# Kernel optimization log

Measured on AMD Instinct MI355X. Metric: run time of the kernel, lower is better.

Reference implementation:

```python
"""Hybrid streaming-encoder trunk: 4 interleaved residual layers.

Layer i uses token mixer (i mod 2):
  0 -> chunked spatial-gating MLP (gMLP SGU, 128-position causal blocks, 16 channel groups)
  1 -> RWKV-7 time mixing (token shift, data-dependent decay, generalized delta-rule state)
Every layer is followed by a gated ConvFFN channel mixer (causal depthwise conv, width 3).
Pre-RMSNorm before every sub-layer, plain residual adds, one final RMSNorm.

Input  x: (BATCH, SEQ, D_MODEL) float32
Output  : (BATCH, SEQ, D_MODEL)
"""
import jax, jax.numpy as jnp
from jax import lax

D_MODEL = 1024
BATCH = 8
SEQ = 4096
DEPTH = 4

CHUNK = 64
N_MIXERS = 2
N_A_LAYERS = (DEPTH + 1) // 2
N_B_LAYERS = DEPTH // 2

SGU_CHUNK = 2 * CHUNK
SGU_HALF = D_MODEL
SGU_GROUPS = 16
SGU_GROUP_DIM = SGU_HALF // SGU_GROUPS

RWKV_HEAD_DIM = 64
RWKV_HEADS = D_MODEL // RWKV_HEAD_DIM
DECAY_LORA = 64
AAA_LORA = 64
GATE_LORA = 160
GN_EPS = 64e-5
N_SHIFT_MIX = 6

FFN_DIM = 2816
CONV_WIDTH = 3
RMS_EPS = 1e-6


def rms_norm(x, g):
    xf = x.astype(jnp.float32)
    y = xf * lax.rsqrt(jnp.mean(xf * xf, axis=-1, keepdims=True) + RMS_EPS)
    return (y * g.astype(jnp.float32)).astype(x.dtype)


def sgu_mixer(h, w_in, b_in, g_v, w_s, b_s, w_out):
    """gMLP spatial gating: out = (u * (W_s v + b)) W_out, W_s lower-triangular per 128-block."""
    B, S, _ = h.shape
    z = jax.nn.gelu(h @ w_in + b_in, approximate=False)
    u, v = jnp.split(z, 2, axis=-1)
    v = rms_norm(v, g_v)
    n_blk = S // SGU_CHUNK
    v = v.reshape(B, n_blk, SGU_CHUNK, SGU_GROUPS, SGU_GROUP_DIM)
    causal = jnp.tril(jnp.ones((SGU_CHUNK, SGU_CHUNK), dtype=bool))
    w_causal = jnp.where(causal[None], w_s, 0)
    v = jnp.einsum('gts,bnsgc->bntgc', w_causal, v) + b_s.T[None, None, :, :, None]
    y = u * v.reshape(B, S, SGU_HALF)
    return y @ w_out


def token_shift(x):
    return jnp.pad(x, ((0, 0), (1, 0), (0, 0)))[:, :-1]


def wkv7_scan(r, w, k, v, a, b):
    """S_t = S_{t-1} diag(w_t) + (S_{t-1} a_t) b_t^T + v_t k_t^T ; y_t = S_t r_t.
    All inputs (B,S,H,N) float32; state (B,H,N_v,N_k)."""
    B, S, H, N = r.shape

    def step(state, inp):
        r_t, w_t, k_t, v_t, a_t, b_t = inp
        sa = jnp.einsum('bhvk,bhk->bhv', state, a_t)
        state = (state * w_t[:, :, None, :]
                 + sa[..., None] * b_t[:, :, None, :]
                 + v_t[..., None] * k_t[:, :, None, :])
        y_t = jnp.einsum('bhvk,bhk->bhv', state, r_t)
        return state, y_t

    xs = tuple(jnp.swapaxes(t, 0, 1) for t in (r, w, k, v, a, b))
    s0 = jnp.zeros((B, H, N, N), jnp.float32)
    _, ys = lax.scan(step, s0, xs)
    return jnp.swapaxes(ys, 0, 1)


def rwkv7_mixer(h, mu, w_r, w_k, w_v, w_o, w0, w1, w2, a0, a1, a2,
                g1, g2, k_k, k_a, r_k, ln_w, ln_b):
    B, S, D = h.shape
    H, N = RWKV_HEADS, RWKV_HEAD_DIM
    f32 = jnp.float32
    xx = token_shift(h) - h
    xr = h + xx * mu[0]
    xw = h + xx * mu[1]
    xk = h + xx * mu[2]
    xv = h + xx * mu[3]
    xa = h + xx * mu[4]
    xg = h + xx * mu[5]
    r = xr @ w_r
    k = xk @ w_k
    v = xv @ w_v
    w = -jax.nn.softplus(-(w0 + jnp.tanh(xw @ w1) @ w2)) - 0.5
    a = jax.nn.sigmoid(a0 + (xa @ a1) @ a2)
    g = jax.nn.sigmoid(xg @ g1) @ g2

    def heads(t):
        return t.reshape(B, S, H, N).astype(f32)

    kk = heads(k * k_k)
    kk = kk * lax.rsqrt(jnp.maximum(jnp.sum(kk * kk, -1, keepdims=True), 1e-24))
    k = k * (1 + (a - 1) * k_a)
    r_h, k_h, v_h, a_h = heads(r), heads(k), heads(v), heads(a)
    decay = jnp.exp(-jnp.exp(heads(w)))
    y = wkv7_scan(r_h, decay, k_h, v_h, -kk, kk * a_h)
    mean = jnp.mean(y, -1, keepdims=True)
    var = jnp.mean(jnp.square(y - mean), -1, keepdims=True)
    y = ((y - mean) * lax.rsqrt(var + GN_EPS)).reshape(B, S, D)
    y = y * ln_w.astype(f32) + ln_b.astype(f32)
    bonus = jnp.sum(r_h * k_h * r_k.astype(f32), -1, keepdims=True) * v_h
    y = (y + bonus.reshape(B, S, D)).astype(h.dtype)
    return (y * g) @ w_o


def conv_ffn(h, w_up, conv_w, conv_b, w_down):
    """Gated MLP with causal depthwise conv (width 3) between up-projection and activation."""
    S = h.shape[1]
    z = h @ w_up
    zp = jnp.pad(z, ((0, 0), (CONV_WIDTH - 1, 0), (0, 0)))
    z = sum(zp[:, j:j + S] * conv_w[j] for j in range(CONV_WIDTH)) + conv_b
    gate, val = jnp.split(z, 2, axis=-1)
    return (jax.nn.silu(gate) * val) @ w_down


def setup_inputs(seed: int = 0) -> dict:
    key = jax.random.key(seed)
    ks = iter(jax.random.split(key, 40))
    f32 = jnp.float32

    def nrm(shape, scale):
        return jax.random.normal(next(ks), shape, f32) * scale

    def gain(shape):
        return 1.0 + 0.05 * jax.random.normal(next(ks), shape, f32)

    D, NA, NB = D_MODEL, N_A_LAYERS, N_B_LAYERS
    H2, F2 = 2 * SGU_HALF, 2 * FFN_DIM
    return {
        "x": nrm((BATCH, SEQ, D), 1.0),
        "norm_mix_g": gain((DEPTH, D)),
        "norm_ffn_g": gain((DEPTH, D)),
        "norm_final_g": gain((D,)),
        "sgu_w_in": nrm((NA, D, H2), D ** -0.5),
        "sgu_b_in": nrm((NA, H2), 0.02),
        "sgu_g_v": gain((NA, SGU_HALF)),
        "sgu_w_s": nrm((NA, SGU_GROUPS, SGU_CHUNK, SGU_CHUNK), 0.5 * SGU_CHUNK ** -0.5),
        "sgu_b_s": gain((NA, SGU_GROUPS, SGU_CHUNK)),
        "sgu_w_out": nrm((NA, SGU_HALF, D), SGU_HALF ** -0.5),
        "rwkv_mu": jax.random.uniform(next(ks), (NB, N_SHIFT_MIX, D), f32),
        "rwkv_w_r": nrm((NB, D, D), D ** -0.5),
        "rwkv_w_k": nrm((NB, D, D), D ** -0.5),
        "rwkv_w_v": nrm((NB, D, D), D ** -0.5),
        "rwkv_w_o": nrm((NB, D, D), D ** -0.5),
        "rwkv_w0": jax.random.uniform(next(ks), (NB, D), f32, minval=-6.0, maxval=-1.0),
        "rwkv_w1": nrm((NB, D, DECAY_LORA), 0.1 * D ** -0.5),
        "rwkv_w2": nrm((NB, DECAY_LORA, D), 0.1 * DECAY_LORA ** -0.5),
        "rwkv_a0": nrm((NB, D), 0.1),
        "rwkv_a1": nrm((NB, D, AAA_LORA), 0.1 * D ** -0.5),
        "rwkv_a2": nrm((NB, AAA_LORA, D), 0.1 * AAA_LORA ** -0.5),
        "rwkv_g1": nrm((NB, D, GATE_LORA), D ** -0.5),
        "rwkv_g2": nrm((NB, GATE_LORA, D), GATE_LORA ** -0.5),
        "rwkv_k_k": 0.85 + 0.05 * jax.random.normal(next(ks), (NB, D), f32),
        "rwkv_k_a": gain((NB, D)),
        "rwkv_r_k": nrm((NB, RWKV_HEADS, RWKV_HEAD_DIM), 0.1),
        "rwkv_ln_w": gain((NB, D)),
        "rwkv_ln_b": nrm((NB, D), 0.02),
        "ffn_w_up": nrm((DEPTH, D, F2), D ** -0.5),
        "ffn_conv_w": nrm((DEPTH, CONV_WIDTH, F2), CONV_WIDTH ** -0.5),
        "ffn_conv_b": nrm((DEPTH, F2), 0.02),
        "ffn_w_down": nrm((DEPTH, FFN_DIM, D), FFN_DIM ** -0.5),
    }


def reference(x, norm_mix_g, norm_ffn_g, norm_final_g,
              sgu_w_in, sgu_b_in, sgu_g_v, sgu_w_s, sgu_b_s, sgu_w_out,
              rwkv_mu, rwkv_w_r, rwkv_w_k, rwkv_w_v, rwkv_w_o,
              rwkv_w0, rwkv_w1, rwkv_w2, rwkv_a0, rwkv_a1, rwkv_a2,
              rwkv_g1, rwkv_g2, rwkv_k_k, rwkv_k_a, rwkv_r_k, rwkv_ln_w, rwkv_ln_b,
              ffn_w_up, ffn_conv_w, ffn_conv_b, ffn_w_down):
    h = x
    for i in range(DEPTH):
        hn = rms_norm(h, norm_mix_g[i])
        j = i // N_MIXERS
        if i % N_MIXERS == 0:
            h = h + sgu_mixer(hn, sgu_w_in[j], sgu_b_in[j], sgu_g_v[j],
                              sgu_w_s[j], sgu_b_s[j], sgu_w_out[j])
        else:
            h = h + rwkv7_mixer(hn, rwkv_mu[j], rwkv_w_r[j], rwkv_w_k[j], rwkv_w_v[j], rwkv_w_o[j],
                                rwkv_w0[j], rwkv_w1[j], rwkv_w2[j],
                                rwkv_a0[j], rwkv_a1[j], rwkv_a2[j],
                                rwkv_g1[j], rwkv_g2[j], rwkv_k_k[j], rwkv_k_a[j], rwkv_r_k[j],
                                rwkv_ln_w[j], rwkv_ln_b[j])
        h = h + conv_ffn(rms_norm(h, norm_ffn_g[i]), ffn_w_up[i], ffn_conv_w[i],
                         ffn_conv_b[i], ffn_w_down[i])
    return rms_norm(h, norm_final_g)
```

## Files before the change

kernel.hip:

```cpp
#include <hip/hip_runtime.h>
#include <hip/hip_cooperative_groups.h>
#include <cstdio>
#include <cstdint>
#include <cmath>
namespace cg = cooperative_groups;
#ifndef MK_PROBE
#define MK_PROBE 0
#endif
#ifndef MK_PROBE_SEL
#define MK_PROBE_SEL 0
#endif
#ifndef MK_PROBE_MODE
#define MK_PROBE_MODE 1
#endif
namespace pg8 {
#define PG8_LAS __attribute__((address_space(3)))
typedef unsigned short bf16_t;
typedef short bf16x8 __attribute__((ext_vector_type(8)));
typedef float f32x4 __attribute__((ext_vector_type(4)));
typedef float f32x2 __attribute__((ext_vector_type(2)));
typedef unsigned u32x4 __attribute__((ext_vector_type(4)));
typedef unsigned u32x2 __attribute__((ext_vector_type(2)));
constexpr int BM = 256, BK = 64, HALF = 128, HTB = HALF * BK * 2  , STAGE_BYTES = 8 * HTB, NXCD = 8, WGM = 8;

__host__ __device__ __forceinline__ int lds_byte(int r, int c) { const int st = (r >> 4) * 2 + (c >> 5), rr = r & 15, cc = c & 31, ob = rr * 64 + cc * 2; return st * 1024 + (ob ^ (((ob >> 9) & 1) << 5)); }
__host__ __device__ __forceinline__ void stage_rc(int b, int& R, int& C) { const int st = b / 1024, sb = b % 1024, swz = sb ^ (((sb >> 9) & 1) << 5); R = (st >> 1) * 16 + swz / 64; C = (st & 1) * 32 + (swz % 64) / 2; }
__host__ __device__ __forceinline__ int perm32(int rho) { const int n = rho >> 4, i = rho & 15; return 8 * (i >> 2) + 4 * n + (i & 3); }

struct Unit { int pm, pn; };
struct Gemm { const bf16_t* A; const bf16_t* Bt; int M, N, K, lda; };

struct StaticOrder {
    int nM, nN, nwg, G, c;
    __host__ __device__ void init(int nM_, int N, int G_, int c_) { nM = nM_; nN = N / BM; nwg = nM * nN; G = G_; c = c_; }
    __host__ __device__ bool next(int i, Unit& u) const {
        const long L = (long)i * G + c; if (L >= nwg) return false;
        int wgid = (int)L; { const int q = nwg / NXCD, r = nwg % NXCD, xcd = wgid % NXCD, off = wgid / NXCD; wgid = (xcd < r ? xcd * (q + 1) : r * (q + 1) + (xcd - r) * q) + off; }
        const int nig = WGM * nN, gid = wgid / nig, fm = gid * WGM, gsz = (nM - fm) < WGM ? (nM - fm) : WGM;
        u.pm = fm + ((wgid % nig) % gsz); u.pn = (wgid % nig) / gsz; return true;
    }
};

__device__ __forceinline__ unsigned cvt_pk_bf16(float lo, float hi) { unsigned r; asm volatile("v_cvt_pk_bf16_f32 %0, %1, %2" : "=v"(r) : "v"(lo), "v"(hi)); return r; }
__device__ __forceinline__ f32x2 gelu_pk(f32x2 v) {
    const f32x2 av = __builtin_elementwise_abs(v), d = av * 0.2316418882f + 1.0f;
    f32x2 t; t.x = __builtin_amdgcn_rcpf(d.x); t.y = __builtin_amdgcn_rcpf(d.y);
    f32x2 q = t * 0.5307027145f + (-0.7265760135f); q = q * t + 0.7107068705f; q = q * t + (-0.142248368f); q = q * t + 0.127414796f; q = q * t;
    const f32x2 s = (v * v) * (-0.72134752044f);
    f32x2 e; e.x = __builtin_amdgcn_exp2f(s.x); e.y = __builtin_amdgcn_exp2f(s.y);
    const f32x2 m = v * (q * e), r = v - m;
    f32x2 o; o.x = v.x < 0.f ? m.x : r.x; o.y = v.y < 0.f ? m.y : r.y; return o;
}

template <class Epi, class Sched, int AMAP, bool KDBL, bool ALIGN_EPI>
__device__ __forceinline__ void gemm_phase(PG8_LAS unsigned char* lds, const int tid, const Gemm g, const Sched& S, const Epi& E) {
    const int wid = __builtin_amdgcn_readfirstlane(tid >> 6), lane = tid & 63, wr = wid >> 2, wc = wid & 3, fr = lane & 15, fq = lane >> 4;
    const int K = g.K, nt = K / BK, lda = g.lda;
    unsigned voffA[2], voffB[2];
#pragma unroll
    for (int i = 0; i < 2; ++i) { int R, C; stage_rc(tid * 16 + i * 8192, R, C); const int Rb = Epi::PERM ? ((R & ~31) + perm32(R & 31)) : R;
        const int Ra = (AMAP == 2) ? (R - 2 * (R >> 6)) : R;
        voffA[i] = (unsigned)(Ra * lda + C) * 2u; voffB[i] = (unsigned)(Rb * K + C) * 2u; }
    const size_t kstep = (size_t)(BK * 2);
    const size_t hstepA = (size_t)((AMAP == 2) ? 124 : HALF) * lda * 2;
    const size_t hstepB = (size_t)HALF * K * 2;
    const size_t tstepB = 2 * hstepB;
    const size_t rowA = (size_t)lda * 2;
    const unsigned ldsw = (unsigned)wid * 1024u;
    const int aoff = lds_byte(wr * 64 + fr, fq * 8), boff = lds_byte(wc * 32 + fr, fq * 8);
#define PG8_ABASE(pm) ((const char*)g.A + (AMAP == 1 ? (size_t)(((pm) >> 4) * 4104 + 8 + ((pm) & 15) * 256) * rowA : (AMAP == 2 ? (size_t)(pm) * 248 * rowA : (size_t)(pm) * 256 * rowA)))
#define PG8_KA(base, t) (KDBL ? ((base) + (size_t)((t) & 15) * kstep - (size_t)((t) >> 4) * rowA) : ((base) + (size_t)(t) * kstep))
#define PG8_SA(b, h) (((b) * 2 + (h)) * HTB)
#define PG8_SB(b, h) ((4 + (b) * 2 + (h)) * HTB)
#define PG8_STAGE(bufoff, gbase, voff) do { _Pragma("unroll") for (int _i = 0; _i < 2; ++_i) \
        __builtin_amdgcn_global_load_lds((const unsigned*)((const char*)(gbase) + (voff)[_i]), (PG8_LAS unsigned*)(lds + (bufoff) + ldsw + _i * 8192), 16, 0, 0); } while (0)
#define PG8_LDA(dst, b, h) do { _Pragma("unroll") for (int m = 0; m < 4; ++m) _Pragma("unroll") for (int k = 0; k < 2; ++k) dst[m][k] = *(const PG8_LAS bf16x8*)(lds + PG8_SA(b, h) + aoff + m * 2048 + k * 1024); } while (0)
#define PG8_LDB(dst, b, h) do { _Pragma("unroll") for (int n = 0; n < 2; ++n) _Pragma("unroll") for (int k = 0; k < 2; ++k) dst[n][k] = *(const PG8_LAS bf16x8*)(lds + PG8_SB(b, h) + boff + n * 2048 + k * 1024); } while (0)
#define PG8_MMA(ai, bj, At, Bt) do { __builtin_amdgcn_s_setprio(1); _Pragma("unroll") for (int m = 0; m < 4; ++m) _Pragma("unroll") for (int n = 0; n < 2; ++n) _Pragma("unroll") for (int k = 0; k < 2; ++k) \
        acc[ai][bj][m][n] = __builtin_amdgcn_mfma_f32_16x16x32_bf16(Bt[n][k], At[m][k], acc[ai][bj][m][n], 0, 0, 0); __builtin_amdgcn_s_setprio(0); } while (0)
#define PG8_WAIT_V(n) asm volatile("s_waitcnt vmcnt(" #n ")" ::: "memory")
#define PG8_WAIT_L(n) asm volatile("s_waitcnt lgkmcnt(" #n ")" ::: "memory")
#define PG8_BAR __builtin_amdgcn_s_barrier()
#define PG8_SCHED __builtin_amdgcn_sched_barrier(0)
    Unit cur, nxt; int ui = 0;
    if (!S.next(0, cur)) return;
    f32x4 acc[2][2][4][2];
#pragma unroll
    for (int a = 0; a < 2; ++a)
#pragma unroll
        for (int b = 0; b < 2; ++b)
#pragma unroll
            for (int m = 0; m < 4; ++m)
#pragma unroll
                for (int n = 0; n < 2; ++n) acc[a][b][m][n] = (f32x4){0.f, 0.f, 0.f, 0.f};
    bf16x8 At[4][2], B0[2][2], B1[2][2];
    const char* cA = PG8_ABASE(cur.pm); const char* cB = (const char*)g.Bt + (size_t)cur.pn * tstepB;
    {
        const char* cA1 = PG8_KA(cA, 1);
        PG8_STAGE(PG8_SB(0, 0), cB, voffB); PG8_STAGE(PG8_SB(0, 1), cB + hstepB, voffB); PG8_STAGE(PG8_SA(0, 0), cA, voffA); PG8_STAGE(PG8_SA(0, 1), cA + hstepA, voffA);
        if (wr == 1) PG8_BAR;
        PG8_WAIT_V(2); PG8_BAR;
        PG8_STAGE(PG8_SB(1, 0), cB + kstep, voffB); PG8_STAGE(PG8_SA(1, 0), cA1, voffA); PG8_STAGE(PG8_SB(1, 1), cB + hstepB + kstep, voffB);
        PG8_WAIT_V(6); PG8_BAR;
    }
    for (;;) {
        const bool has_next = S.next(ui + 1, nxt);
        const char* nA = has_next ? PG8_ABASE(nxt.pm) : cA; const char* nB = has_next ? (const char*)g.Bt + (size_t)nxt.pn * tstepB : cB;
        for (int t = 0; t < nt; t += 2) {
            const bool last = (t == nt - 2);
            const char* a1 = PG8_KA(cA, t + 1);
            const char* a2 = last ? nA : PG8_KA(cA, t + 2); const char* b2 = last ? nB : cB + (size_t)(t + 2) * kstep;
            const char* a3 = last ? PG8_KA(nA, 1) : PG8_KA(cA, t + 3); const char* b3 = b2 + kstep;
            PG8_LDB(B0, 0, 0); PG8_LDB(B1, 0, 1); PG8_SCHED; PG8_LDA(At, 0, 0); PG8_STAGE(PG8_SA(1, 1), a1 + hstepA, voffA);
            PG8_WAIT_V(8); PG8_WAIT_L(0); PG8_BAR; PG8_MMA(0, 0, At, B0); PG8_MMA(0, 1, At, B1); PG8_BAR; PG8_SCHED;
            PG8_LDA(At, 0, 1); PG8_STAGE(PG8_SB(0, 0), b2, voffB); PG8_STAGE(PG8_SB(0, 1), b2 + hstepB, voffB); PG8_STAGE(PG8_SA(0, 0), a2, voffA);
            PG8_WAIT_V(8); PG8_WAIT_L(0); PG8_BAR; PG8_MMA(1, 0, At, B0); PG8_MMA(1, 1, At, B1); PG8_BAR; PG8_SCHED;
            PG8_LDB(B0, 1, 0); PG8_LDB(B1, 1, 1); PG8_SCHED; PG8_LDA(At, 1, 0); PG8_STAGE(PG8_SA(0, 1), a2 + hstepA, voffA);
            PG8_WAIT_V(8); PG8_WAIT_L(0); PG8_BAR; PG8_MMA(0, 0, At, B0); PG8_MMA(0, 1, At, B1); PG8_BAR; PG8_SCHED;
            PG8_LDA(At, 1, 1); PG8_STAGE(PG8_SB(1, 0), b3, voffB); PG8_STAGE(PG8_SB(1, 1), b3 + hstepB, voffB); PG8_STAGE(PG8_SA(1, 0), a3, voffA);
            PG8_WAIT_V(8); PG8_WAIT_L(0); PG8_BAR; PG8_MMA(1, 0, At, B0); PG8_MMA(1, 1, At, B1); PG8_BAR; PG8_SCHED;
        }
        if constexpr (ALIGN_EPI) { if (wr == 0) PG8_BAR; }
        E(acc, cur, wr, wc, fr, fq);
        if (!has_next) break;
#pragma unroll
        for (int a = 0; a < 2; ++a)
#pragma unroll
            for (int b = 0; b < 2; ++b)
#pragma unroll
                for (int m = 0; m < 4; ++m)
// ... 168 lines not shown
            { const int g0 = u.pm * 248 - 2 + 62 * (2 * ai + wr);
              const bool seqstart = ((g0 + 63) & (SEQ - 1)) < 65 || g0 < 0;
#pragma unroll
              for (int m = 0; m < 4; ++m) tt[m] = seqstart ? ((gbase + 16 * m) & (SEQ - 1)) : 2; }
#pragma unroll
            for (int n = 0; n < 2; ++n) {
                conv4(acc[ai][0][0][n], acc[ai][0][1][n], acc[ai][0][2][n], acc[ai][0][3][n], rs, tt, cw + f0 + 4 * n, cb + f0 + 4 * n, fr);
                asm volatile("" ::: "memory");
                conv4(acc[ai][1][0][n], acc[ai][1][1][n], acc[ai][1][2][n], acc[ai][1][3][n], rs, tt, cw + FF + f0 + 4 * n, cb + FF + f0 + 4 * n, fr);
                asm volatile("" ::: "memory");
#pragma unroll
                for (int m = 0; m < 4; ++m) { const int g = gbase + 16 * m;
                    if ((m > 0 || fr >= 2) && g < M) { const f32x4 gt = acc[ai][0][m][n], vl = acc[ai][1][m][n]; f32x4 o;
#pragma unroll
                        for (int e = 0; e < 4; ++e) o[e] = gt[e] * sigmoidf_(gt[e]) * vl[e];
                        u32x2 w; w.x = cvt_pk_bf16(o[0], o[1]); w.y = cvt_pk_bf16(o[2], o[3]);
                        *(u32x2*)(ACT + (size_t)g * FF + f0 + 4 * n) = w; } }
            }
        }
    }
};
struct EpiRkv {
    static constexpr bool PERM = true;
    bf16_t* R; bf16_t* WA; bf16_t* GL;
    __device__ __forceinline__ void operator()(const f32x4 (&acc)[2][2][4][2], const Unit& u, int wr, int wc, int fr, int fq) const {
        const int mode = u.pn < 12 ? 0 : (u.pn == 12 ? 1 : 2);
        bf16_t* base; int ldc, colt;
        if (mode == 0) { base = R + (size_t)(u.pn >> 2) * ((size_t)M * D); ldc = D; colt = (u.pn & 3) * 256 + wc * 32 + 8 * fq; }
        else if (mode == 1) { base = WA; ldc = 128; colt = wc * 32 + 8 * fq; }
        else { base = GL; ldc = 256; colt = wc * 32 + 8 * fq; }
#pragma unroll
        for (int ai = 0; ai < 2; ++ai)
#pragma unroll
            for (int m = 0; m < 4; ++m) { const int row = u.pm * 256 + ai * 128 + wr * 64 + m * 16 + fr;
                bf16_t* rowp = base + (size_t)row * ldc + colt;
#pragma unroll
                for (int bj = 0; bj < 2; ++bj) { f32x4 v0 = acc[ai][bj][m][0], v1 = acc[ai][bj][m][1];
                    if (mode == 1) { if (bj == 1) continue;
                        if (wc < 2) {
#pragma unroll
                            for (int e = 0; e < 4; ++e) { v0[e] = tanhf(v0[e]); v1[e] = tanhf(v1[e]); } } }
                    else if (mode == 2) {
#pragma unroll
                        for (int e = 0; e < 4; ++e) { v0[e] = sigmoidf_(v0[e]); v1[e] = sigmoidf_(v1[e]); } }
                    u32x4 w; w.x = cvt_pk_bf16(v0[0], v0[1]); w.y = cvt_pk_bf16(v0[2], v0[3]); w.z = cvt_pk_bf16(v1[0], v1[1]); w.w = cvt_pk_bf16(v1[2], v1[3]);
                    *(u32x4*)(rowp + bj * 128) = w; } }
    }
};

typedef const __attribute__((address_space(4))) Args* CA;
struct Ctx { LAS unsigned char* lds; int tid, lane, wave, G, bid; };

__device__ __forceinline__ void conv_mat(const Ctx& c, const float* src, int ldsrc, int K, int N, int Kp, int Np, bf16_t* dst, int ldd, int n_off, int k_off, const float* sc, int mode, int rot) {
    LAS float* tile = (LAS float*)c.lds;
    const int nnb = Np / 64, nit = (Kp / 64) * nnb; const int start = (c.bid + c.G - (rot % c.G)) % c.G;
    for (int it = start; it < nit; it += c.G) {
        const int kb = it / nnb, nb = it % nnb, k0 = kb * 64, n0 = nb * 64;
// ... 9 lines not shown
    }
}

__device__ __forceinline__ void phase_static_weights(const Ctx& c, CA a, int j);
__device__ __forceinline__ void phase_prologue(const Ctx& c, CA a) {
    float* ss = (float*)(a->ws + WS_PA);
    const int gw = c.bid * 8 + c.wave, NGW = c.G * 8;
    bf16_t* hb = (bf16_t*)(a->ws + WS_A);
    for (int m = gw; m < M; m += NGW) {
        const f32x4* xr = (const f32x4*)(a->in[I_X] + (size_t)m * D) + c.lane; u32x2* br = (u32x2*)(hb + (size_t)m * D) + c.lane;
        float s = 0.f;
#pragma unroll
        for (int j = 0; j < 4; ++j) { const f32x4 v = xr[64 * j]; s += (v.x * v.x + v.y * v.y) + (v.z * v.z + v.w * v.w); u32x2 w; w.x = cvt_pk_bf16(v.x, v.y); w.y = cvt_pk_bf16(v.z, v.w); br[64 * j] = w; }
        s = wave_sum(s); if (c.lane < 16) ss[(size_t)m * 16 + c.lane] = c.lane == 0 ? s : 0.f;
    }
    phase_static_weights(c, a, 0);
}
__device__ __forceinline__ void phase_static_weights(const Ctx& c, CA a, int j) {
    int rot = 0;
    {
        unsigned char* wj = a->ws + WS_WSTAT + (size_t)j * WJ_STRIDE;
        conv_mat(c, a->in[I_SWIN] + (size_t)j * D * 2048, 2048, D, 2048, D, 2048, (bf16_t*)(wj + WJ_IN), D, 0, 0, a->in[I_NMIX] + (size_t)(2 * j) * D, 1, rot); rot += 512;
        conv_mat(c, a->in[I_SWOUT] + (size_t)j * D * D, D, D, D, D, D, (bf16_t*)(wj + WJ_OUT), D, 0, 0, nullptr, 0, rot); rot += 256;
        const float* mu = a->in[I_MU] + (size_t)j * 6 * D; bf16_t* rkv = (bf16_t*)(wj + WJ_RKV);
#define CONV_BIG(IDX, Q, MUB) do { conv_mat(c, a->in[IDX] + (size_t)j * D * D, D, D, D, D, D, rkv, 2048, (Q) * 1024, 0, mu + (MUB) * D, 2, rot); rot += 256; \
            conv_mat(c, a->in[IDX] + (size_t)j * D * D, D, D, D, D, D, rkv, 2048, (Q) * 1024, 1024, mu + (MUB) * D, 1, rot); rot += 256; } while (0)
        CONV_BIG(I_WR, 0, 0); CONV_BIG(I_WK, 1, 2); CONV_BIG(I_WV, 2, 3);
#undef CONV_BIG
        conv_mat(c, a->in[I_W1] + (size_t)j * D * 64, 64, D, 64, D, 64, rkv, 2048, 3072, 0, mu + 1 * D, 2, rot); rot += 16;
        conv_mat(c, a->in[I_W1] + (size_t)j * D * 64, 64, D, 64, D, 64, rkv, 2048, 3072, 1024, mu + 1 * D, 1, rot); rot += 16;
        conv_mat(c, a->in[I_A1] + (size_t)j * D * 64, 64, D, 64, D, 64, rkv, 2048, 3136, 0, mu + 4 * D, 2, rot); rot += 16;
        conv_mat(c, a->in[I_A1] + (size_t)j * D * 64, 64, D, 64, D, 64, rkv, 2048, 3136, 1024, mu + 4 * D, 1, rot); rot += 16;
        conv_mat(c, nullptr, 0, 0, 0, 2048, 128, rkv, 2048, 3200, 0, nullptr, 0, rot); rot += 64;
        conv_mat(c, a->in[I_G1] + (size_t)j * D * 160, 160, D, 160, D, 256, rkv, 2048, 3328, 0, mu + 5 * D, 2, rot); rot += 64;
        conv_mat(c, a->in[I_G1] + (size_t)j * D * 160, 160, D, 160, D, 256, rkv, 2048, 3328, 1024, mu + 5 * D, 1, rot); rot += 64;
        bf16_t* l2wa = (bf16_t*)(wj + WJ_L2WA);
        conv_mat(c, a->in[I_W2] + (size_t)j * 64 * D, D, 64, D, 64, D, l2wa, 128, 0, 0, nullptr, 0, rot); rot += 16;
        conv_mat(c, nullptr, 0, 0, 0, 64, D, l2wa, 128, 0, 64, nullptr, 0, rot); rot += 16;
        conv_mat(c, nullptr, 0, 0, 0, 64, D, l2wa, 128, 1024, 0, nullptr, 0, rot); rot += 16;
        conv_mat(c, a->in[I_A2] + (size_t)j * 64 * D, D, 64, D, 64, D, l2wa, 128, 1024, 64, nullptr, 0, rot); rot += 16;
        conv_mat(c, a->in[I_G2] + (size_t)j * 160 * D, D, 160, D, 256, D, (bf16_t*)(wj + WJ_L2G), 256, 0, 0, nullptr, 0, rot); rot += 64;
        conv_mat(c, a->in[I_WO] + (size_t)j * D * D, D, D, D, D, D, (bf16_t*)(wj + WJ_O), D, 0, 0, nullptr, 0, rot); rot += 256;
    }
}
__device__ __forceinline__ void phase_ffn_weights(const Ctx& c, CA a, int layer) {
    for (int pn = 0; pn < FF / 128; ++pn) {
        conv_mat(c, a->in[I_FUP] + (size_t)layer * D * FF2 + pn * 128, FF2, D, 128, D, 128, (bf16_t*)(a->ws + WS_WFFN), D, pn * 256, 0, a->in[I_NFFN] + (size_t)layer * D, 1, pn * 64);
        conv_mat(c, a->in[I_FUP] + (size_t)layer * D * FF2 + FF + pn * 128, FF2, D, 128, D, 128, (bf16_t*)(a->ws + WS_WFFN), D, pn * 256 + 128, 0, a->in[I_NFFN] + (size_t)layer * D, 1, pn * 64 + 32);
    }
// ... 53 lines not shown
    const bf16_t* Z = (const bf16_t*)(a->ws + P_Z); bf16_t* ACT = (bf16_t*)(a->ws + P_ACT) + (size_t)half * (M / 2) * FF;
    const float* cw = a->in[I_FCW] + (size_t)layer * 3 * FF2; const float* cb = a->in[I_FCB] + (size_t)layer * FF2;
    const int gt = c.bid * 512 + c.tid, NT = c.G * 512;
    for (int idx = gt; idx < (M / 2) * (FF / 8); idx += NT) {
        const int ml = idx / (FF / 8), f = (idx % (FF / 8)) * 8, t = ml & (SEQ - 1);
        float gsum[8], vsum[8];
#pragma unroll
        for (int e = 0; e < 8; ++e) { gsum[e] = cb[f + e]; vsum[e] = cb[FF + f + e]; }
#pragma unroll
        for (int jj = 0; jj < 3; ++jj) { const int dt = 2 - jj; if (t - dt < 0) continue;
            const u32x4 zg = *(const u32x4*)(Z + (size_t)(ml - dt) * FF2 + f), zv = *(const u32x4*)(Z + (size_t)(ml - dt) * FF2 + FF + f);
            const float* wg = cw + (size_t)jj * FF2 + f; const float* wv = wg + FF;
            const unsigned zgw[4] = {zg.x, zg.y, zg.z, zg.w}, zvw[4] = {zv.x, zv.y, zv.z, zv.w};
#pragma unroll
            for (int e = 0; e < 4; ++e) { gsum[2 * e] += wg[2 * e] * bflo(zgw[e]); gsum[2 * e + 1] += wg[2 * e + 1] * bfhi(zgw[e]); vsum[2 * e] += wv[2 * e] * bflo(zvw[e]); vsum[2 * e + 1] += wv[2 * e + 1] * bfhi(zvw[e]); } }
        float o[8];
#pragma unroll
        for (int e = 0; e < 8; ++e) o[e] = gsum[e] * sigmoidf_(gsum[e]) * vsum[e];
        u32x4 w; w.x = cvt_pk_bf16(o[0], o[1]); w.y = cvt_pk_bf16(o[2], o[3]); w.z = cvt_pk_bf16(o[4], o[5]); w.w = cvt_pk_bf16(o[6], o[7]);
        *(u32x4*)(ACT + (size_t)ml * FF + f) = w;
    }
}

__device__ __forceinline__ void phase_rwkv_prep(const Ctx& c, CA a, int layer) {
    const float* ss = (const float*)(a->ws + WS_PA); const float* g = a->in[I_NMIX] + (size_t)layer * D;
    bf16_t* hn = (bf16_t*)(a->ws + WS_A);
    const int gw = c.bid * 8 + c.wave, NGW = c.G * 8;
    f32x4 gg[4];
#pragma unroll
    for (int j = 0; j < 4; ++j) gg[j] = *((const f32x4*)g + c.lane + 64 * j);
    for (int m = gw; m < M; m += NGW) {
        const float rs = row_rstd(ss, m);
        const f32x4* hr = (const f32x4*)(a->out + (size_t)m * D) + c.lane; const int prow = (m >> 12) * SEQP + PADR + (m & (SEQ - 1));
        u32x2* br = (u32x2*)(hn + (size_t)prow * D) + c.lane;
#pragma unroll
        for (int j = 0; j < 4; ++j) { const f32x4 v = hr[64 * j] * rs * gg[j]; u32x2 w; w.x = cvt_pk_bf16(v.x, v.y); w.y = cvt_pk_bf16(v.z, v.w); br[64 * j] = w; }
    }
    for (int r = gw; r < BATCH * PADR; r += NGW) { const int prow = (r / PADR) * SEQP + (r % PADR); u32x2* br = (u32x2*)(hn + (size_t)prow * D) + c.lane;
#pragma unroll
        for (int j = 0; j < 4; ++j) br[64 * j] = (u32x2){0u, 0u}; }
}

__device__ __forceinline__ f32x4 bf4(u32x2 w) { return (f32x4){bflo(w.x), bfhi(w.x), bflo(w.y), bfhi(w.y)}; }
__device__ __forceinline__ float hsum4(f32x4 p) { return (p.x + p.y) + (p.z + p.w); }
__device__ __forceinline__ float sum16(float v) { v = sum8(v); v += dpp_f<0x140>(v); return v; }
__device__ __forceinline__ f32x4 bf4lo(u32x4 w) { return (f32x4){bflo(w.x), bfhi(w.x), bflo(w.y), bfhi(w.y)}; }
__device__ __forceinline__ f32x4 bf4hi(u32x4 w) { return (f32x4){bflo(w.z), bfhi(w.z), bflo(w.w), bfhi(w.w)}; }
__device__ __forceinline__ void phase_scan(const Ctx& c, CA a, int j, int rp_out) {
    constexpr int CH = 32, NCH = SEQ / CH, VSZ = CH * 64, YSZ = CH * 32;
    LAS float* BIG = (LAS float*)c.lds; LAS float* VB = BIG + 2 * 5 * VSZ; LAS float* YB = VB + 4 * VSZ; LAS float* BON = YB + 3 * YSZ;
    bf16_t* R = (bf16_t*)(a->ws + P_R); const bf16_t* Kb = (const bf16_t*)(a->ws + P_K); const bf16_t* Vb = (const bf16_t*)(a->ws + P_V);
    const bf16_t* LWb = (const bf16_t*)(a->ws + P_LW); const bf16_t* LAb = (const bf16_t*)(a->ws + P_LA); const bf16_t* Gb = (const bf16_t*)(a->ws + WS_A);
    if (c.G != 256) return;
    const int unit = c.bid, b = unit >> 5, hh = (unit >> 1) & 15, half = unit & 1;
    unsigned long long* slot_own = (unsigned long long*)(a->ws + WS_XS) + (size_t)(j * 256 + unit) * 256; const unsigned long long* slot_par = (const unsigned long long*)(a->ws + WS_XS) + (size_t)(j * 256 + (unit ^ 1)) * 256;
    const bool cons = c.tid < 256;
    __syncthreads();
    if (cons) {
        const int rp = c.tid >> 3, q = c.tid & 7, row = 32 * half + rp;
        f32x4 S0 = (f32x4){0.f, 0.f, 0.f, 0.f}, S1 = S0;
        __builtin_amdgcn_s_setprio(2);
// ... 155 lines not shown
        if (old + 1u == (gen + 1u) * nloc) {
            __builtin_amdgcn_fence(__ATOMIC_RELEASE, "agent");
            asm volatile("s_waitcnt vmcnt(0)" ::: "memory");
            const unsigned og = xb_add(&bar[XB_TOP], 1u);
            const unsigned tg = og / nx;
            if (og + 1u == (tg + 1u) * nx) xb_add(&bar[XB_TOPGEN], 1u);
            else XB_SPIN(xb_ld(&bar[XB_TOPGEN]) == tg, bar);
            __builtin_amdgcn_fence(__ATOMIC_ACQUIRE, "agent");
            xb_add(&bar[XB_XGEN(b.x)], 1u);
            asm volatile("s_waitcnt vmcnt(0)" ::: "memory");
        } else {
            XB_SPIN(xb_ld(&bar[XB_XGEN(b.x)]) == gen, bar);
            __builtin_amdgcn_fence(__ATOMIC_ACQUIRE, "agent");
            asm volatile("s_waitcnt vmcnt(0)" ::: "memory");
        }
    }
    __syncthreads();
}

constexpr int SLOTS = 11, NPH = 2 + 4 * SLOTS;
__host__ __device__ inline bool phase_active(int p) {
    if (p == 0 || p == NPH - 1) return true;
    const int i = (p - 1) / SLOTS, s = (p - 1) % SLOTS;
    if (s >= 5) return s == 6 || s == 10;
    return (i & 1) ? true : (s < 3);
}

__global__ void __launch_bounds__(512, 2) mk_fwd(Args a_) {
    extern __shared__ __attribute__((aligned(16))) unsigned char lds_raw[];
    int tid_ = threadIdx.x, bid_ = blockIdx.x, G_ = gridDim.x;
    volatile LAS unsigned* xst = (volatile LAS unsigned*)((LAS unsigned char*)lds_raw + 131072 + 64);
    if (tid_ < 2) xst[tid_] = 0u;
    __syncthreads();
    const XcdBarrier xbar = xcd_barrier_post((unsigned*)(a_.ws + WS_CTL), xst);
    CA a = (CA)__builtin_amdgcn_kernarg_segment_ptr();
    const int ph_lo = a_.ph_lo, ph_hi = a_.ph_hi;
    for (int p = ph_lo; p < ph_hi; ++p) {
        if (!phase_active(p)) continue;
        const int PL = (p - 1) / SLOTS, PS = (p - 1) % SLOTS; (void)PL; (void)PS;
        const int nrep = (MK_PROBE && p < NPH - 1 && (MK_PROBE_SEL)) ? 2 : 1;
        for (int rp = 0; rp < nrep; ++rp) {
        if (rp) cg::this_grid().sync();
        asm volatile("" : "+s"(a), "+s"(bid_), "+s"(G_)); asm volatile("" : "+v"(tid_));
        Ctx c; c.lds = (LAS unsigned char*)lds_raw; c.tid = tid_; c.lane = c.tid & 63; c.wave = __builtin_amdgcn_readfirstlane(c.tid >> 6); c.G = G_; c.bid = bid_;
        bf16_t* regA = (bf16_t*)(a->ws + WS_A);
        if (p == 0) phase_prologue(c, a);
        else if (p == NPH - 1) phase_final(c, a);
        else {
            const int layer = (p - 1) / SLOTS, s = (p - 1) % SLOTS, j = layer >> 1;
            unsigned char* wj = a->ws + WS_WSTAT + (size_t)j * WJ_STRIDE;
            float* ss_mix = (float*)(a->ws + WS_PA); float* ss_ffn = (float*)(a->ws + WS_PB); float* ss_next = ss_mix;
            if (s < 5 && !(layer & 1)) {
                if (s == 0) {
                    pg8::Gemm g{regA, (const bf16_t*)(wj + WJ_IN), M, 2048, D, D}; pg8::StaticOrder S; S.init(M / 256, 2048, c.G, c.bid);
                    EpiSguIn E{(bf16_t*)(a->ws + P_U), (bf16_t*)(a->ws + P_SV), ss_mix, a->in[I_SBIN] + (size_t)j * 2048, (float*)(a->ws + WS_PV)};
                    pg8::gemm_phase<EpiSguIn, pg8::StaticOrder, 0, false, true>(c.lds, c.tid, g, S, E);
                } else if (s == 1) { phase_ffn_weights(c, a, layer); phase_sgu_spatial(c, a, j, rp); }
                else {
                    pg8::Gemm g{(const bf16_t*)(a->ws + P_U), (const bf16_t*)(wj + WJ_OUT), M, D, D, D}; pg8::StaticOrder S; S.init(M / 256, D, c.G, c.bid);
                    EpiResid E{layer == 0 ? a->in[I_X] : (const float*)a->out, a->out, regA, ss_ffn};
                    pg8::gemm_phase<EpiResid, pg8::StaticOrder, 0, false, true>(c.lds, c.tid, g, S, E);
                }
            } else if (s < 5) {
                if (s == 0) { phase_rwkv_prep(c, a, layer); phase_ffn_weights(c, a, layer); if (layer == 1) phase_static_weights(c, a, 1); }
                else if (s == 1) {
                    pg8::Gemm g{regA, (const bf16_t*)(wj + WJ_RKV), M, 3584, 2048, D}; pg8::StaticOrder S; S.init(M / 256, 3584, c.G, c.bid);
                    EpiRkv E{(bf16_t*)(a->ws + P_R), (bf16_t*)(a->ws + P_WA), (bf16_t*)(a->ws + P_GL)};
                    pg8::gemm_phase<EpiRkv, pg8::StaticOrder, 1, true, true>(c.lds, c.tid, g, S, E);
                } else if (s == 2) {
                    { int kq = 128; asm volatile("" : "+s"(kq)); pg8::Gemm g{(const bf16_t*)(a->ws + P_WA), (const bf16_t*)(wj + WJ_L2WA), M, 2048, kq, kq}; pg8::StaticOrder S; S.init(M / 256, 2048, c.G, c.bid);
                      EpiStore<false> E{(bf16_t*)(a->ws + P_LW), D, 2, (size_t)M * D, nullptr};
                      pg8::gemm_phase<EpiStore<false>, pg8::StaticOrder, 0, false, true>(c.lds, c.tid, g, S, E); }
                    asm volatile("" : "+s"(a), "+s"(c.bid), "+s"(c.G), "+s"(wj)); asm volatile("" : "+v"(c.tid));
                    { int kq = 256; asm volatile("" : "+s"(kq)); pg8::Gemm g{(const bf16_t*)(a->ws + P_GL), (const bf16_t*)(wj + WJ_L2G), M, D, kq, kq}; pg8::StaticOrder S; S.init(M / 256, D, c.G, c.bid);
                      EpiStore<false> E{regA, D, 2, 0, nullptr};
                      pg8::gemm_phase<EpiStore<false>, pg8::StaticOrder, 0, false, true>(c.lds, c.tid, g, S, E); }
                } else if (s == 3) phase_scan(c, a, j, 0);
                else {
                    pg8::Gemm g{(const bf16_t*)(a->ws + P_R), (const bf16_t*)(wj + WJ_O), M, D, D, D}; pg8::StaticOrder S; S.init(M / 256, D, c.G, c.bid);
                    EpiResid E{a->out, a->out, regA, ss_ffn};
                    pg8::gemm_phase<EpiResid, pg8::StaticOrder, 0, false, true>(c.lds, c.tid, g, S, E);
                }
            }
            else if (s == 6) {
                pg8::Gemm g{regA - 2 * D, (const bf16_t*)(a->ws + WS_WFFN), M, FF2, D, D}; pg8::StaticOrder S; S.init(133, FF2, c.G, c.bid);
                EpiFfnUp E{(bf16_t*)(a->ws + P_ACT), ss_ffn, a->in[I_FCW] + (size_t)layer * 3 * FF2, a->in[I_FCB] + (size_t)layer * FF2};
                pg8::gemm_phase<EpiFfnUp, pg8::StaticOrder, 2, false, true>(c.lds, c.tid, g, S, E);
            }
            else {
                pg8::Gemm g{(const bf16_t*)(a->ws + P_ACT), (const bf16_t*)(a->ws + WS_WDOWN), M, D, FF, FF}; pg8::StaticOrder S; S.init(M / 256, D, c.G, c.bid);
                EpiResid E{a->out, a->out, layer == 1 ? regA : (bf16_t*)nullptr, ss_next};
                pg8::gemm_phase<EpiResid, pg8::StaticOrder, 0, false, true>(c.lds, c.tid, g, S, E);
            }
        }
        }
        if (p + 1 < ph_hi) { if (p == 0) cg::this_grid().sync(); else xcd_barrier(xbar); }
    }
}

constexpr int LDS_BYTES = 147456;
#ifndef MK_ONE_LAUNCH
#define MK_ONE_LAUNCH 1
#endif
extern "C" void kernel_launch(void* const* d_in, const int* in_sizes, int n_in, void* d_out, int out_size, void* d_ws, size_t ws_size, hipStream_t stream) {
    static int grid = 0;
    if (grid == 0) {
        if (n_in != 32 || out_size != M * D || ws_size < WS_END) { fprintf(stderr, "kernel_launch: unexpected shapes (n_in %d out %d ws %zu, need %zu)\n", n_in, out_size, ws_size, (size_t)WS_END); grid = -1; return; }
        int dev = 0, cus = 0, per_cu = 0;
        (void)hipGetDevice(&dev); (void)hipDeviceGetAttribute(&cus, hipDeviceAttributeMultiprocessorCount, dev);
        if (hipFuncSetAttribute((const void*)mk_fwd, hipFuncAttributeMaxDynamicSharedMemorySize, LDS_BYTES) != hipSuccess) { fprintf(stderr, "kernel_launch: hipFuncSetAttribute failed\n"); grid = -1; return; }
        (void)hipOccupancyMaxActiveBlocksPerMultiprocessor(&per_cu, (const void*)mk_fwd, 512, LDS_BYTES);
        if (per_cu < 1) per_cu = 1;
        grid = cus * 1;
// ... 17 lines not shown
```

Baseline: 6.768 ms.

## Precompute token-shift mixes for RWKV projections instead of doubled-K GEMM

The fused r/k/v projection used to run a K=2048 GEMM over [x, x_prev] with the mu-scaled weights stacked, so the token-shift mix was folded into the weights. Now the prep phase writes the three mixed activations (r, k, v) explicitly, in two halves of M. The r/k/v GEMM then runs with K=1024 against plain converted weights through a new A-addressing mode, and only the small LoRA part keeps the doubled-K path. The intent is to halve the FLOPs of the largest RWKV GEMM. In exchange it writes and reads three extra activation tensors and adds more phases and grid barriers.

```diff
diff --git a/kernel.hip b/kernel.hip
--- a/kernel.hip
+++ b/kernel.hip
@@ -28,7 +28,7 @@
 __host__ __device__ __forceinline__ int perm32(int rho) { const int n = rho >> 4, i = rho & 15; return 8 * (i >> 2) + 4 * n + (i & 3); }
 
 struct Unit { int pm, pn; };
-struct Gemm { const bf16_t* A; const bf16_t* Bt; int M, N, K, lda; };
+struct Gemm { const bf16_t* A; const bf16_t* Bt; int M, N, K, lda; size_t astride; };
 
 struct StaticOrder {
     int nM, nN, nwg, G, c;
@@ -68,7 +68,7 @@
     const size_t rowA = (size_t)lda * 2;
     const unsigned ldsw = (unsigned)wid * 1024u;
     const int aoff = lds_byte(wr * 64 + fr, fq * 8), boff = lds_byte(wc * 32 + fr, fq * 8);
-#define PG8_ABASE(pm) ((const char*)g.A + (AMAP == 1 ? (size_t)(((pm) >> 4) * 4104 + 8 + ((pm) & 15) * 256) * rowA : (AMAP == 2 ? (size_t)(pm) * 248 * rowA : (size_t)(pm) * 256 * rowA)))
+#define PG8_ABASE(pm, pn) ((const char*)g.A + (AMAP == 3 ? (size_t)((pn) >> 2) * g.astride + (size_t)(pm) * 256 * rowA : AMAP == 1 ? (size_t)(((pm) >> 4) * 4104 + 8 + ((pm) & 15) * 256) * rowA : (AMAP == 2 ? (size_t)(pm) * 248 * rowA : (size_t)(pm) * 256 * rowA)))
 #define PG8_KA(base, t) (KDBL ? ((base) + (size_t)((t) & 15) * kstep - (size_t)((t) >> 4) * rowA) : ((base) + (size_t)(t) * kstep))
 #define PG8_SA(b, h) (((b) * 2 + (h)) * HTB)
 #define PG8_SB(b, h) ((4 + (b) * 2 + (h)) * HTB)
@@ -94,7 +94,7 @@
 #pragma unroll
                 for (int n = 0; n < 2; ++n) acc[a][b][m][n] = (f32x4){0.f, 0.f, 0.f, 0.f};
     bf16x8 At[4][2], B0[2][2], B1[2][2];
-    const char* cA = PG8_ABASE(cur.pm); const char* cB = (const char*)g.Bt + (size_t)cur.pn * tstepB;
+    const char* cA = PG8_ABASE(cur.pm, cur.pn); const char* cB = (const char*)g.Bt + (size_t)cur.pn * tstepB;
     {
         const char* cA1 = PG8_KA(cA, 1);
         PG8_STAGE(PG8_SB(0, 0), cB, voffB); PG8_STAGE(PG8_SB(0, 1), cB + hstepB, voffB); PG8_STAGE(PG8_SA(0, 0), cA, voffA); PG8_STAGE(PG8_SA(0, 1), cA + hstepA, voffA);
@@ -105,7 +105,7 @@
     }
     for (;;) {
         const bool has_next = S.next(ui + 1, nxt);
-        const char* nA = has_next ? PG8_ABASE(nxt.pm) : cA; const char* nB = has_next ? (const char*)g.Bt + (size_t)nxt.pn * tstepB : cB;
+        const char* nA = has_next ? PG8_ABASE(nxt.pm, nxt.pn) : cA; const char* nB = has_next ? (const char*)g.Bt + (size_t)nxt.pn * tstepB : cB;
         for (int t = 0; t < nt; t += 2) {
             const bool last = (t == nt - 2);
             const char* a1 = PG8_KA(cA, t + 1);
@@ -320,17 +320,17 @@
 };
 struct EpiRkv {
     static constexpr bool PERM = true;
-    bf16_t* R; bf16_t* WA; bf16_t* GL;
+    bf16_t* R; bf16_t* WA; bf16_t* GL; int row_off, pn_off;
     __device__ __forceinline__ void operator()(const f32x4 (&acc)[2][2][4][2], const Unit& u, int wr, int wc, int fr, int fq) const {
-        const int mode = u.pn < 12 ? 0 : (u.pn == 12 ? 1 : 2);
+        const int pne = u.pn + pn_off; const int mode = pne < 12 ? 0 : (pne == 12 ? 1 : 2);
         bf16_t* base; int ldc, colt;
-        if (mode == 0) { base = R + (size_t)(u.pn >> 2) * ((size_t)M * D); ldc = D; colt = (u.pn & 3) * 256 + wc * 32 + 8 * fq; }
+        if (mode == 0) { base = R + (size_t)(pne >> 2) * ((size_t)M * D); ldc = D; colt = (pne & 3) * 256 + wc * 32 + 8 * fq; }
         else if (mode == 1) { base = WA; ldc = 128; colt = wc * 32 + 8 * fq; }
         else { base = GL; ldc = 256; colt = wc * 32 + 8 * fq; }
 #pragma unroll
         for (int ai = 0; ai < 2; ++ai)
 #pragma unroll
-            for (int m = 0; m < 4; ++m) { const int row = u.pm * 256 + ai * 128 + wr * 64 + m * 16 + fr;
+            for (int m = 0; m < 4; ++m) { const int row = row_off + u.pm * 256 + ai * 128 + wr * 64 + m * 16 + fr;
                 bf16_t* rowp = base + (size_t)row * ldc + colt;
 #pragma unroll
                 for (int bj = 0; bj < 2; ++bj) { f32x4 v0 = acc[ai][bj][m][0], v1 = acc[ai][bj][m][1];
@@ -386,9 +386,8 @@
         unsigned char* wj = a->ws + WS_WSTAT + (size_t)j * WJ_STRIDE;
         conv_mat(c, a->in[I_SWIN] + (size_t)j * D * 2048, 2048, D, 2048, D, 2048, (bf16_t*)(wj + WJ_IN), D, 0, 0, a->in[I_NMIX] + (size_t)(2 * j) * D, 1, rot); rot += 512;
         conv_mat(c, a->in[I_SWOUT] + (size_t)j * D * D, D, D, D, D, D, (bf16_t*)(wj + WJ_OUT), D, 0, 0, nullptr, 0, rot); rot += 256;
-        const float* mu = a->in[I_MU] + (size_t)j * 6 * D; bf16_t* rkv = (bf16_t*)(wj + WJ_RKV);
-#define CONV_BIG(IDX, Q, MUB) do { conv_mat(c, a->in[IDX] + (size_t)j * D * D, D, D, D, D, D, rkv, 2048, (Q) * 1024, 0, mu + (MUB) * D, 2, rot); rot += 256; \
-            conv_mat(c, a->in[IDX] + (size_t)j * D * D, D, D, D, D, D, rkv, 2048, (Q) * 1024, 1024, mu + (MUB) * D, 1, rot); rot += 256; } while (0)
+        const float* mu = a->in[I_MU] + (size_t)j * 6 * D; bf16_t* rkv3 = (bf16_t*)(wj + WJ_RKV); bf16_t* rkv = (bf16_t*)(wj + WJ_RKV + 6 * MiB) - (size_t)3072 * 2048;
+#define CONV_BIG(IDX, Q, MUB) do { conv_mat(c, a->in[IDX] + (size_t)j * D * D, D, D, D, D, D, rkv3, 1024, (Q) * 1024, 0, nullptr, 0, rot); rot += 256; } while (0)
         CONV_BIG(I_WR, 0, 0); CONV_BIG(I_WK, 1, 2); CONV_BIG(I_WV, 2, 3);
 #undef CONV_BIG
         conv_mat(c, a->in[I_W1] + (size_t)j * D * 64, 64, D, 64, D, 64, rkv, 2048, 3072, 0, mu + 1 * D, 2, rot); rot += 16;
@@ -488,21 +487,35 @@
     }
 }
 
-__device__ __forceinline__ void phase_rwkv_prep(const Ctx& c, CA a, int layer) {
-    const float* ss = (const float*)(a->ws + WS_PA); const float* g = a->in[I_NMIX] + (size_t)layer * D;
-    bf16_t* hn = (bf16_t*)(a->ws + WS_A);
+__device__ __forceinline__ void phase_rwkv_prep(const Ctx& c, CA a, int layer, int mode) {
+    const float* ss = (const float*)(a->ws + WS_PA); const float* g = a->in[I_NMIX] + (size_t)layer * D; const float* mu = a->in[I_MU] + (size_t)(layer >> 1) * 6 * D;
+    bf16_t* hn = (bf16_t*)(a->ws + WS_A); bf16_t* X = (bf16_t*)(a->ws + P_LW);
     const int gw = c.bid * 8 + c.wave, NGW = c.G * 8;
-    f32x4 gg[4];
-#pragma unroll
-    for (int j = 0; j < 4; ++j) gg[j] = *((const f32x4*)g + c.lane + 64 * j);
-    for (int m = gw; m < M; m += NGW) {
-        const float rs = row_rstd(ss, m);
-        const f32x4* hr = (const f32x4*)(a->out + (size_t)m * D) + c.lane; const int prow = (m >> 12) * SEQP + PADR + (m & (SEQ - 1));
-        u32x2* br = (u32x2*)(hn + (size_t)prow * D) + c.lane;
-#pragma unroll
-        for (int j = 0; j < 4; ++j) { const f32x4 v = hr[64 * j] * rs * gg[j]; u32x2 w; w.x = cvt_pk_bf16(v.x, v.y); w.y = cvt_pk_bf16(v.z, v.w); br[64 * j] = w; }
-    }
-    for (int r = gw; r < BATCH * PADR; r += NGW) { const int prow = (r / PADR) * SEQP + (r % PADR); u32x2* br = (u32x2*)(hn + (size_t)prow * D) + c.lane;
+    f32x4 gg[4], mr[4], mk[4], mv[4];
+#pragma unroll
+    for (int j = 0; j < 4; ++j) { gg[j] = *((const f32x4*)g + c.lane + 64 * j); mr[j] = *((const f32x4*)mu + c.lane + 64 * j); mk[j] = *((const f32x4*)(mu + 2 * D) + c.lane + 64 * j); mv[j] = *((const f32x4*)(mu + 3 * D) + c.lane + 64 * j); }
+    for (int m = gw + (mode ? M / 2 : 0); m < M; m += NGW) {
+        const float rs = row_rstd(ss, m); const int t = m & (SEQ - 1);
+        const f32x4* hr = (const f32x4*)(a->out + (size_t)m * D) + c.lane;
+        f32x4 cur[4];
+#pragma unroll
+        for (int j = 0; j < 4; ++j) cur[j] = hr[64 * j] * rs * gg[j];
+        if (mode == 0) { const int prow = (m >> 12) * SEQP + PADR + t; u32x2* br = (u32x2*)(hn + (size_t)prow * D) + c.lane;
+#pragma unroll
+            for (int j = 0; j < 4; ++j) { u32x2 w; w.x = cvt_pk_bf16(cur[j].x, cur[j].y); w.y = cvt_pk_bf16(cur[j].z, cur[j].w); br[64 * j] = w; } }
+        if (mode == 1 || m < M / 2) {
+            const float rsp = t > 0 ? row_rstd(ss, m - 1) : 0.f; const f32x4* hp = (const f32x4*)(a->out + (size_t)(t > 0 ? m - 1 : m) * D) + c.lane;
+            const size_t lo = (size_t)(m & (M / 2 - 1)) * D;
+            u32x2* xr = (u32x2*)(X + lo) + c.lane; u32x2* xk = (u32x2*)(X + (size_t)(M / 2) * D + lo) + c.lane; u32x2* xv = (u32x2*)(X + (size_t)M * D + lo) + c.lane;
+#pragma unroll
+            for (int j = 0; j < 4; ++j) { const f32x4 dl = hp[64 * j] * rsp * gg[j] - cur[j];
+                const f32x4 vr = cur[j] + dl * mr[j], vk = cur[j] + dl * mk[j], vv = cur[j] + dl * mv[j]; u32x2 w;
+                w.x = cvt_pk_bf16(vr.x, vr.y); w.y = cvt_pk_bf16(vr.z, vr.w); xr[64 * j] = w;
+                w.x = cvt_pk_bf16(vk.x, vk.y); w.y = cvt_pk_bf16(vk.z, vk.w); xk[64 * j] = w;
+                w.x = cvt_pk_bf16(vv.x, vv.y); w.y = cvt_pk_bf16(vv.z, vv.w); xv[64 * j] = w; }
+        }
+    }
+    if (mode == 0) for (int r = gw; r < BATCH * PADR; r += NGW) { const int prow = (r / PADR) * SEQP + (r % PADR); u32x2* br = (u32x2*)(hn + (size_t)prow * D) + c.lane;
 #pragma unroll
         for (int j = 0; j < 4; ++j) br[64 * j] = (u32x2){0u, 0u}; }
 }
@@ -704,8 +717,8 @@
 __host__ __device__ inline bool phase_active(int p) {
     if (p == 0 || p == NPH - 1) return true;
     const int i = (p - 1) / SLOTS, s = (p - 1) % SLOTS;
-    if (s >= 5) return s == 6 || s == 10;
-    return (i & 1) ? true : (s < 3);
+    if (s >= 8) return s == 8 || s == 10;
+    return (i & 1) ? (s <= 5 || s == 7) : (s < 3);
 }
 
 __global__ void __launch_bounds__(512, 2) mk_fwd(Args a_) {
@@ -732,45 +745,51 @@
             const int layer = (p - 1) / SLOTS, s = (p - 1) % SLOTS, j = layer >> 1;
             unsigned char* wj = a->ws + WS_WSTAT + (size_t)j * WJ_STRIDE;
             float* ss_mix = (float*)(a->ws + WS_PA); float* ss_ffn = (float*)(a->ws + WS_PB); float* ss_next = ss_mix;
-            if (s < 5 && !(layer & 1)) {
+            if (s < 8 && !(layer & 1)) {
                 if (s == 0) {
-                    pg8::Gemm g{regA, (const bf16_t*)(wj + WJ_IN), M, 2048, D, D}; pg8::StaticOrder S; S.init(M / 256, 2048, c.G, c.bid);
+                    pg8::Gemm g{regA, (const bf16_t*)(wj + WJ_IN), M, 2048, D, D, 0}; pg8::StaticOrder S; S.init(M / 256, 2048, c.G, c.bid);
                     EpiSguIn E{(bf16_t*)(a->ws + P_U), (bf16_t*)(a->ws + P_SV), ss_mix, a->in[I_SBIN] + (size_t)j * 2048, (float*)(a->ws + WS_PV)};
                     pg8::gemm_phase<EpiSguIn, pg8::StaticOrder, 0, false, true>(c.lds, c.tid, g, S, E);
                 } else if (s == 1) { phase_ffn_weights(c, a, layer); phase_sgu_spatial(c, a, j, rp); }
                 else {
-                    pg8::Gemm g{(const bf16_t*)(a->ws + P_U), (const bf16_t*)(wj + WJ_OUT), M, D, D, D}; pg8::StaticOrder S; S.init(M / 256, D, c.G, c.bid);
+                    pg8::Gemm g{(const bf16_t*)(a->ws + P_U), (const bf16_t*)(wj + WJ_OUT), M, D, D, D, 0}; pg8::StaticOrder S; S.init(M / 256, D, c.G, c.bid);
                     EpiResid E{layer == 0 ? a->in[I_X] : (const float*)a->out, a->out, regA, ss_ffn};
                     pg8::gemm_phase<EpiResid, pg8::StaticOrder, 0, false, true>(c.lds, c.tid, g, S, E);
                 }
-            } else if (s < 5) {
-                if (s == 0) { phase_rwkv_prep(c, a, layer); phase_ffn_weights(c, a, layer); if (layer == 1) phase_static_weights(c, a, 1); }
-                else if (s == 1) {
-                    pg8::Gemm g{regA, (const bf16_t*)(wj + WJ_RKV), M, 3584, 2048, D}; pg8::StaticOrder S; S.init(M / 256, 3584, c.G, c.bid);
-                    EpiRkv E{(bf16_t*)(a->ws + P_R), (bf16_t*)(a->ws + P_WA), (bf16_t*)(a->ws + P_GL)};
-                    pg8::gemm_phase<EpiRkv, pg8::StaticOrder, 1, true, true>(c.lds, c.tid, g, S, E);
-                } else if (s == 2) {
-                    { int kq = 128; asm volatile("" : "+s"(kq)); pg8::Gemm g{(const bf16_t*)(a->ws + P_WA), (const bf16_t*)(wj + WJ_L2WA), M, 2048, kq, kq}; pg8::StaticOrder S; S.init(M / 256, 2048, c.G, c.bid);
+            } else if (s < 8) {
+                if (s == 0) { phase_rwkv_prep(c, a, layer, 0); phase_ffn_weights(c, a, layer); if (layer == 1) phase_static_weights(c, a, 1); }
+                else if (s == 2) phase_rwkv_prep(c, a, layer, 1);
+                else if (s == 1 || s == 3) {
+                    { pg8::Gemm g{(const bf16_t*)(a->ws + P_LW), (const bf16_t*)(wj + WJ_RKV), M / 2, 3072, D, D, (size_t)(M / 2) * D * 2}; pg8::StaticOrder S; S.init(M / 512, 3072, c.G, c.bid);
+                      EpiRkv E{(bf16_t*)(a->ws + P_R), (bf16_t*)(a->ws + P_WA), (bf16_t*)(a->ws + P_GL), s == 3 ? M / 2 : 0, 0};
+                      pg8::gemm_phase<EpiRkv, pg8::StaticOrder, 3, false, true>(c.lds, c.tid, g, S, E); }
+                    if (s == 1) {
+                      asm volatile("" : "+s"(a), "+s"(c.bid), "+s"(c.G), "+s"(wj)); asm volatile("" : "+v"(c.tid));
+                      pg8::Gemm g{(const bf16_t*)(a->ws + WS_A), (const bf16_t*)(wj + WJ_RKV + 6 * MiB), M, 512, 2048, D, 0}; pg8::StaticOrder S; S.init(M / 256, 512, c.G, c.bid);
+                      EpiRkv E{(bf16_t*)(a->ws + P_R), (bf16_t*)(a->ws + P_WA), (bf16_t*)(a->ws + P_GL), 0, 12};
+                      pg8::gemm_phase<EpiRkv, pg8::StaticOrder, 1, true, true>(c.lds, c.tid, g, S, E); }
+                } else if (s == 4) {
+                    { int kq = 128; asm volatile("" : "+s"(kq)); pg8::Gemm g{(const bf16_t*)(a->ws + P_WA), (const bf16_t*)(wj + WJ_L2WA), M, 2048, kq, kq, 0}; pg8::StaticOrder S; S.init(M / 256, 2048, c.G, c.bid);
                       EpiStore<false> E{(bf16_t*)(a->ws + P_LW), D, 2, (size_t)M * D, nullptr};
                       pg8::gemm_phase<EpiStore<false>, pg8::StaticOrder, 0, false, true>(c.lds, c.tid, g, S, E); }
                     asm volatile("" : "+s"(a), "+s"(c.bid), "+s"(c.G), "+s"(wj)); asm volatile("" : "+v"(c.tid));
-                    { int kq = 256; asm volatile("" : "+s"(kq)); pg8::Gemm g{(const bf16_t*)(a->ws + P_GL), (const bf16_t*)(wj + WJ_L2G), M, D, kq, kq}; pg8::StaticOrder S; S.init(M / 256, D, c.G, c.bid);
+                    { int kq = 256; asm volatile("" : "+s"(kq)); pg8::Gemm g{(const bf16_t*)(a->ws + P_GL), (const bf16_t*)(wj + WJ_L2G), M, D, kq, kq, 0}; pg8::StaticOrder S; S.init(M / 256, D, c.G, c.bid);
                       EpiStore<false> E{regA, D, 2, 0, nullptr};
                       pg8::gemm_phase<EpiStore<false>, pg8::StaticOrder, 0, false, true>(c.lds, c.tid, g, S, E); }
-                } else if (s == 3) phase_scan(c, a, j, 0);
+                } else if (s == 5) phase_scan(c, a, j, 0);
                 else {
-                    pg8::Gemm g{(const bf16_t*)(a->ws + P_R), (const bf16_t*)(wj + WJ_O), M, D, D, D}; pg8::StaticOrder S; S.init(M / 256, D, c.G, c.bid);
+                    pg8::Gemm g{(const bf16_t*)(a->ws + P_R), (const bf16_t*)(wj + WJ_O), M, D, D, D, 0}; pg8::StaticOrder S; S.init(M / 256, D, c.G, c.bid);
                     EpiResid E{a->out, a->out, regA, ss_ffn};
                     pg8::gemm_phase<EpiResid, pg8::StaticOrder, 0, false, true>(c.lds, c.tid, g, S, E);
                 }
             }
-            else if (s == 6) {
-                pg8::Gemm g{regA - 2 * D, (const bf16_t*)(a->ws + WS_WFFN), M, FF2, D, D}; pg8::StaticOrder S; S.init(133, FF2, c.G, c.bid);
+            else if (s == 8) {
+                pg8::Gemm g{regA - 2 * D, (const bf16_t*)(a->ws + WS_WFFN), M, FF2, D, D, 0}; pg8::StaticOrder S; S.init(133, FF2, c.G, c.bid);
                 EpiFfnUp E{(bf16_t*)(a->ws + P_ACT), ss_ffn, a->in[I_FCW] + (size_t)layer * 3 * FF2, a->in[I_FCB] + (size_t)layer * FF2};
                 pg8::gemm_phase<EpiFfnUp, pg8::StaticOrder, 2, false, true>(c.lds, c.tid, g, S, E);
             }
             else {
-                pg8::Gemm g{(const bf16_t*)(a->ws + P_ACT), (const bf16_t*)(a->ws + WS_WDOWN), M, D, FF, FF}; pg8::StaticOrder S; S.init(M / 256, D, c.G, c.bid);
+                pg8::Gemm g{(const bf16_t*)(a->ws + P_ACT), (const bf16_t*)(a->ws + WS_WDOWN), M, D, FF, FF, 0}; pg8::StaticOrder S; S.init(M / 256, D, c.G, c.bid);
                 EpiResid E{a->out, a->out, layer == 1 ? regA : (bf16_t*)nullptr, ss_next};
                 pg8::gemm_phase<EpiResid, pg8::StaticOrder, 0, false, true>(c.lds, c.tid, g, S, E);
             }
```

Measured after the change: 6.568 ms. 1.03x faster.
